# Kernel optimization log

Measured on AMD Instinct MI355X. Metric: run time of the kernel, lower is better.

## Reference

```python
import jax, jax.numpy as jnp
from jax import lax
import numpy as np

D_MODEL = 1024
BATCH = 4
SEQ = 4096
DEPTH = 2
DEC_BATCH = 128
DEC_SEQ = 4
PAST_LEN = 16384

HEAD_DIM = 64
SWA_Q_HEADS = 8
SWA_KV_HEADS = 2
SWA_GROUP = SWA_Q_HEADS // SWA_KV_HEADS
WINDOW = 128
ROPE_THETA = 10000.0
GLA_HEADS = 4
GLA_DK = 64
GLA_DV = 128
GLA_LOWRANK = 16
GLA_GATE_TEMP = 16.0
GLA_CHUNK = 64
MEM_LEN = 256
XA_HEADS = 4
XA_HEAD_DIM = 128
XA_W = XA_HEADS * XA_HEAD_DIM
D_FF = 2816
EPS = 1e-6

SWA_Q_W = SWA_Q_HEADS * HEAD_DIM
SWA_KV_W = SWA_KV_HEADS * HEAD_DIM
GLA_K_W = GLA_HEADS * GLA_DK
GLA_V_W = GLA_HEADS * GLA_DV
MIX_W = SWA_Q_W + GLA_V_W
_IN_WIDTHS = (SWA_Q_W, SWA_KV_W, SWA_KV_W, GLA_K_W, GLA_K_W, GLA_V_W, GLA_V_W, GLA_LOWRANK)
IN_W = sum(_IN_WIDTHS)
IN_SPLITS = tuple(int(s) for s in np.cumsum(_IN_WIDTHS)[:-1])


def rms_norm(x, g):
    xf = x.astype(jnp.float32)
    y = xf * lax.rsqrt(jnp.mean(xf * xf, axis=-1, keepdims=True) + EPS)
    return (y * g.astype(jnp.float32)).astype(x.dtype)


def rope(x, pos):
    half = x.shape[-1] // 2
    inv = ROPE_THETA ** (-jnp.arange(half, dtype=jnp.float32) / half)
    ang = pos.astype(jnp.float32)[:, None] * inv[None, :]
    cos = jnp.cos(ang)[None, :, None, :]
    sin = jnp.sin(ang)[None, :, None, :]
    xf = x.astype(jnp.float32)
    x1, x2 = xf[..., :half], xf[..., half:]
    return jnp.concatenate([x1 * cos - x2 * sin, x2 * cos + x1 * sin], axis=-1).astype(x.dtype)


def swiglu(x, wg, wu, wd):
    return (jax.nn.silu(x @ wg) * (x @ wu)) @ wd


def _swa_core(q, kc, vc, sinks, valid):
    s = jnp.einsum('bnqhgd,bnkhd->bnhgqk', q, kc, preferred_element_type=jnp.float32) * HEAD_DIM ** -0.5
    s = jnp.where(valid[None, :, None, None], s, -jnp.inf)
    sink = sinks.astype(jnp.float32).reshape(1, 1, SWA_KV_HEADS, SWA_GROUP, 1, 1)
    m = jnp.maximum(jnp.max(s, axis=-1, keepdims=True), sink)
    e = jnp.exp(s - m)
    pr = e / (jnp.sum(e, axis=-1, keepdims=True) + jnp.exp(sink - m))
    return jnp.einsum('bnhgqk,bnkhd->bnqhgd', pr.astype(vc.dtype), vc)


def swa_prompt(q, k, v, sinks):
    B, T, Hq, D = q.shape
    nb = T // WINDOW
    qb = q.reshape(B, nb, WINDOW, SWA_KV_HEADS, SWA_GROUP, D)

    def band(z):
        zb = z.reshape(B, nb, WINDOW, SWA_KV_HEADS, D)
        prev = jnp.concatenate([jnp.zeros_like(zb[:, :1]), zb[:, :-1]], axis=1)
        return jnp.concatenate([prev, zb], axis=2)

    i = jnp.arange(WINDOW)[:, None]
    j = jnp.arange(2 * WINDOW)[None, :]
    rel = WINDOW + i - j
    n = jnp.arange(nb)[:, None, None]
    valid = ((rel >= 0) & (rel < WINDOW))[None] & ((n > 0) | (j[None] >= WINDOW))
    o = _swa_core(qb, band(k), band(v), sinks, valid)
    return o.reshape(B, T, Hq * D)


def swa_decode(q, kcat, vcat, sinks):
    B, T, Hq, D = q.shape
    Tk = kcat.shape[1]
    i = jnp.arange(T)[:, None]
    j = jnp.arange(Tk)[None, :]
    rel = WINDOW + i - j
    valid = ((rel >= 0) & (rel < WINDOW))[None]
    o = _swa_core(q.reshape(B, 1, T, SWA_KV_HEADS, SWA_GROUP, D), kcat[:, None], vcat[:, None], sinks, valid)
    return o.reshape(B, T, Hq * D)


def gla_chunked(q, k, v, log_a, s0):
    B, T, H, DK = q.shape
    C = min(GLA_CHUNK, T)
    n = T // C

    def to_chunks(z):
        return z.reshape(B, n, C, H, z.shape[-1]).transpose(1, 0, 3, 2, 4)

    causal = jnp.tril(jnp.ones((C, C), dtype=bool))

    def step(S, inp):
        qc, kc, vc, gc = inp
        b = jnp.cumsum(gc, axis=-2)
        b_last = b[..., -1:, :]
        q_t = qc * jnp.exp(b)
        k_t = kc * jnp.exp(-b)
        A = jnp.where(causal, jnp.einsum('bhqd,bhkd->bhqk', q_t, k_t), 0.0)
        o = jnp.einsum('bhqd,bhdv->bhqv', q_t, S) + jnp.einsum('bhqk,bhkv->bhqv', A, vc)
        k_dec = kc * jnp.exp(b_last - b)
        S_new = jnp.exp(b_last)[..., 0, :, None] * S + jnp.einsum('bhkd,bhkv->bhdv', k_dec, vc)
        return S_new, o

    S, o = lax.scan(step, s0, (to_chunks(q), to_chunks(k), to_chunks(v), to_chunks(log_a)))
    o = o.transpose(1, 0, 3, 2, 4).reshape(B, T, H, v.shape[-1])
    return o, S


def hybrid_mix(h, pos, p, swa_cache, gla_state):
    B, T, _ = h.shape
    z = h @ p['w_in']
    q_s, k_s, v_s, q_g, k_g, v_g, g_g, lr = jnp.split(z, IN_SPLITS, axis=-1)
    q_s = rope(rms_norm(q_s.reshape(B, T, SWA_Q_HEADS, HEAD_DIM), p['swa_q_norm']), pos)
    k_s = rope(rms_norm(k_s.reshape(B, T, SWA_KV_HEADS, HEAD_DIM), p['swa_k_norm']), pos)
    v_s = v_s.reshape(B, T, SWA_KV_HEADS, HEAD_DIM)
    if swa_cache is None:
        a_out = swa_prompt(q_s, k_s, v_s, p['swa_sinks'])
        new_k, new_v = k_s[:, -WINDOW:], v_s[:, -WINDOW:]
    else:
        kcat = jnp.concatenate([swa_cache[0].astype(k_s.dtype), k_s], axis=1)
        vcat = jnp.concatenate([swa_cache[1].astype(v_s.dtype), v_s], axis=1)
        a_out = swa_decode(q_s, kcat, vcat, p['swa_sinks'])
        new_k, new_v = kcat[:, -WINDOW:], vcat[:, -WINDOW:]
    qf = q_g.reshape(B, T, GLA_HEADS, GLA_DK).astype(jnp.float32) * GLA_DK ** -0.5
    kf = k_g.reshape(B, T, GLA_HEADS, GLA_DK).astype(jnp.float32)
    vf = v_g.reshape(B, T, GLA_HEADS, GLA_DV).astype(jnp.float32)
    log_a = jax.nn.log_sigmoid((lr @ p['gla_w_gate'] + p['gla_b_gate']).astype(jnp.float32)) / GLA_GATE_TEMP
    log_a = log_a.reshape(B, T, GLA_HEADS, GLA_DK)
    if gla_state is None:
        s0 = jnp.zeros((B, GLA_HEADS, GLA_DK, GLA_DV), jnp.float32)
    else:
        s0 = gla_state.astype(jnp.float32)
    o, S = gla_chunked(qf, kf, vf, log_a, s0)
    o = rms_norm(o, p['gla_out_norm']).astype(h.dtype) * jax.nn.silu(g_g.reshape(B, T, GLA_HEADS, GLA_DV))
    mix = jnp.concatenate([a_out, o.reshape(B, T, GLA_V_W)], axis=-1) @ p['w_out']
    return mix, new_k, new_v, S.astype(h.dtype)


def mem_kv(mem, p):
    Bm, M, _ = mem.shape
    m = rms_norm(mem, p['mem_norm'])
    k = rms_norm((m @ p['xa_wk']).reshape(Bm, M, XA_HEADS, XA_HEAD_DIM), p['xa_k_norm'])
    v = (m @ p['xa_wv']).reshape(Bm, M, XA_HEADS, XA_HEAD_DIM)
    return k, v


def cross_attn(h, mk, mv, p):
    B, T, _ = h.shape
    q = rms_norm((h @ p['xa_wq']).reshape(B, T, XA_HEADS, XA_HEAD_DIM), p['xa_q_norm'])
    s = jnp.einsum('bqhd,bkhd->bhqk', q, mk.astype(q.dtype), preferred_element_type=jnp.float32) * XA_HEAD_DIM ** -0.5
    a = jax.nn.softmax(s, axis=-1).astype(h.dtype)
    o = jnp.einsum('bhqk,bkhd->bqhd', a, mv.astype(h.dtype)).reshape(B, T, XA_W)
    return o @ p['xa_wo']


def decoder_layer(x, pos, p, swa_cache, gla_state, mk, mv):
    x = x + 0.5 * swiglu(rms_norm(x, p['ffn1_norm']), p['ffn1_wg'], p['ffn1_wu'], p['ffn1_wd'])
    mix, nk, nv, S = hybrid_mix(rms_norm(x, p['mix_norm']), pos, p, swa_cache, gla_state)
    x = x + mix
    x = x + cross_attn(rms_norm(x, p['xa_norm']), mk, mv, p)
    x = x + 0.5 * swiglu(rms_norm(x, p['ffn2_norm']), p['ffn2_wg'], p['ffn2_wu'], p['ffn2_wd'])
    return x, nk, nv, S


def setup_inputs(seed: int = 0) -> dict:
    key = jax.random.key(seed)
    ks = iter(jax.random.split(key, 64))
    L = DEPTH

    def nrm(shape, scale=1.0):
        return jax.random.normal(next(ks), shape, jnp.float32) * scale

    def w(shape, fan_in):
        return nrm(shape, fan_in ** -0.5)

    def gain(shape):
        return 1.0 + nrm(shape, 0.02)

    return {
        'x_prompt': nrm((BATCH, SEQ, D_MODEL)),
        'x_sample': nrm((DEC_BATCH, DEC_SEQ, D_MODEL)),
        'cache_swa_k': nrm((L, DEC_BATCH, WINDOW, SWA_KV_HEADS, HEAD_DIM)),
        'cache_swa_v': nrm((L, DEC_BATCH, WINDOW, SWA_KV_HEADS, HEAD_DIM)),
        'state_gla': nrm((L, DEC_BATCH, GLA_HEADS, GLA_DK, GLA_DV)),
        'cache_mem_k': nrm((L, DEC_BATCH, MEM_LEN, XA_HEADS, XA_HEAD_DIM)),
        'cache_mem_v': nrm((L, DEC_BATCH, MEM_LEN, XA_HEADS, XA_HEAD_DIM)),
        'mem_prompt': nrm((BATCH, MEM_LEN, D_MODEL)),
        'ffn1_norm': gain((L, D_MODEL)),
        'ffn1_wg': w((L, D_MODEL, D_FF), D_MODEL),
        'ffn1_wu': w((L, D_MODEL, D_FF), D_MODEL),
        'ffn1_wd': w((L, D_FF, D_MODEL), D_FF),
        'mix_norm': gain((L, D_MODEL)),
        'w_in': w((L, D_MODEL, IN_W), D_MODEL),
        'swa_q_norm': gain((L, HEAD_DIM)),
        'swa_k_norm': gain((L, HEAD_DIM)),
        'swa_sinks': nrm((L, SWA_Q_HEADS), 0.5),
        'gla_w_gate': w((L, GLA_LOWRANK, GLA_K_W), GLA_LOWRANK),
        'gla_b_gate': nrm((L, GLA_K_W), 0.1),
        'gla_out_norm': gain((L, GLA_DV)),
        'w_out': w((L, MIX_W, D_MODEL), MIX_W),
        'xa_norm': gain((L, D_MODEL)),
        'mem_norm': gain((L, D_MODEL)),
        'xa_wq': w((L, D_MODEL, XA_W), D_MODEL),
        'xa_wk': w((L, D_MODEL, XA_W), D_MODEL),
        'xa_wv': w((L, D_MODEL, XA_W), D_MODEL),
        'xa_q_norm': gain((L, XA_HEAD_DIM)),
        'xa_k_norm': gain((L, XA_HEAD_DIM)),
        'xa_wo': w((L, XA_W, D_MODEL), XA_W),
        'ffn2_norm': gain((L, D_MODEL)),
        'ffn2_wg': w((L, D_MODEL, D_FF), D_MODEL),
        'ffn2_wu': w((L, D_MODEL, D_FF), D_MODEL),
        'ffn2_wd': w((L, D_FF, D_MODEL), D_FF),
    }


def reference(x_prompt, x_sample, cache_swa_k, cache_swa_v, state_gla, cache_mem_k, cache_mem_v,
              mem_prompt, ffn1_norm, ffn1_wg, ffn1_wu, ffn1_wd, mix_norm, w_in, swa_q_norm,
              swa_k_norm, swa_sinks, gla_w_gate, gla_b_gate, gla_out_norm, w_out, xa_norm, mem_norm,
              xa_wq, xa_wk, xa_wv, xa_q_norm, xa_k_norm, xa_wo, ffn2_norm, ffn2_wg, ffn2_wu, ffn2_wd):
    pos_p = jnp.arange(x_prompt.shape[1])
    pos_s = PAST_LEN + jnp.arange(x_sample.shape[1])
    yp, ys = x_prompt, x_sample
    kp_l, vp_l, sp_l, mkp_l, mvp_l, ks_l, vs_l, ss_l = [], [], [], [], [], [], [], []
    for l in range(DEPTH):
        p = {name: arr[l] for name, arr in (
            ('ffn1_norm', ffn1_norm), ('ffn1_wg', ffn1_wg), ('ffn1_wu', ffn1_wu), ('ffn1_wd', ffn1_wd),
            ('mix_norm', mix_norm), ('w_in', w_in), ('swa_q_norm', swa_q_norm), ('swa_k_norm', swa_k_norm),
            ('swa_sinks', swa_sinks), ('gla_w_gate', gla_w_gate), ('gla_b_gate', gla_b_gate),
# ... rest of the reference not shown
```

## Files before the change

### kernel.hip

```cpp
#include <hip/hip_runtime.h>
#include <hip/hip_cooperative_groups.h>
#include <cstdio>
#include <cstdint>
namespace cg = cooperative_groups;

#define LAS __attribute__((address_space(3)))
#define DI __device__ __forceinline__
typedef unsigned short bf16_t;
typedef short bf16x8 __attribute__((ext_vector_type(8)));
typedef float f32x4 __attribute__((ext_vector_type(4)));
typedef unsigned u32x4 __attribute__((ext_vector_type(4)));
typedef unsigned u32x2 __attribute__((ext_vector_type(2)));
typedef short v4i16_t __attribute__((ext_vector_type(4)));
#define MFMA16(a, b, c) __builtin_amdgcn_mfma_f32_16x16x32_bf16((a), (b), (c), 0, 0, 0)

constexpr int TP = 16384, TS = 512, T = TP + TS, DM = 1024, FF = 2816, SEQ = 4096;
constexpr int INWP = 2560;
constexpr float EPS = 1e-6f;
constexpr size_t O_Y = 0, O_KP = 17301504, O_VP = 17432576, O_GP = 17563648, O_MKP = 17825792, O_MVP = 18874368, O_KS = 19922944, O_VS = 24117248, O_GS = 28311552;
constexpr size_t al(size_t x) { return (x + 4095) & ~(size_t)4095; }
constexpr size_t WS_RSS = 0;
constexpr size_t WS_RSSM = al(WS_RSS + (size_t)9 * T * 4);
constexpr size_t WS_ROPE = al(WS_RSSM + 1024 * 4);
constexpr size_t WS_XB = al(WS_ROPE + (size_t)4100 * 32 * 8);
// ... 343 lines not shown
            }
    }
};

template <int D, int NKT, bool HAS_SINK>
DI void attn16(const bf16x8 (&qf)[D / 32], LAS unsigned char* Kl, int kpitch, LAS unsigned char* Vt, int vpitch, int key0, int jlo, int jhi,
               float scale, float sink, bf16_t* orow, bool wr_ok, int fr, int fq) {
    f32x4 s[NKT];
#pragma unroll
    for (int t = 0; t < NKT; ++t) {
        s[t] = (f32x4){0.f, 0.f, 0.f, 0.f};
#pragma unroll
        for (int ks = 0; ks < D / 32; ++ks) { const bf16x8 kf = *(const LAS bf16x8*)(Kl + (key0 + 16 * t + fr) * kpitch + (32 * ks + 8 * fq) * 2); s[t] = MFMA16(kf, qf[ks], s[t]); }
    }
    float m = -INFINITY;
#pragma unroll
    for (int t = 0; t < NKT; ++t)
#pragma unroll
        for (int r = 0; r < 4; ++r) { const int j = key0 + 16 * t + 4 * fq + r; const float v = (j >= jlo && j <= jhi) ? s[t][r] * scale : -INFINITY; s[t][r] = v; m = fmaxf(m, v); }
    m = fmaxf(m, __shfl_xor(m, 16)); m = fmaxf(m, __shfl_xor(m, 32));
    if (HAS_SINK) m = fmaxf(m, sink);
    if (m == -INFINITY) m = 0.f;
    float sum = 0.f;
#pragma unroll
    for (int t = 0; t < NKT; ++t)
#pragma unroll
        for (int r = 0; r < 4; ++r) { const float e = __expf(s[t][r] - m); s[t][r] = e; sum += e; }
    sum += __shfl_xor(sum, 16); sum += __shfl_xor(sum, 32);
    if (HAS_SINK) sum += __expf(sink - m);
    const float inv = sum > 0.f ? 1.f / sum : 0.f;
    f32x4 o[D / 16];
#pragma unroll
    for (int dt = 0; dt < D / 16; ++dt) o[dt] = (f32x4){0.f, 0.f, 0.f, 0.f};
#pragma unroll
    for (int kk = 0; kk < NKT / 2; ++kk) {
        u32x4 pw; pw.x = pk2(s[2 * kk][0] * inv, s[2 * kk][1] * inv); pw.y = pk2(s[2 * kk][2] * inv, s[2 * kk][3] * inv);
        pw.z = pk2(s[2 * kk + 1][0] * inv, s[2 * kk + 1][1] * inv); pw.w = pk2(s[2 * kk + 1][2] * inv, s[2 * kk + 1][3] * inv);
        const bf16x8 pf = __builtin_bit_cast(bf16x8, pw);
#pragma unroll
        for (int dt = 0; dt < D / 16; ++dt) {
            const LAS unsigned char* vp = Vt + (key0 + 32 * kk + 4 * fq + (fr >> 2)) * vpitch + 32 * dt + 8 * (fr & 3);
            const u32x2 lo = __builtin_bit_cast(u32x2, __builtin_amdgcn_ds_read_tr16_b64_v4i16((LAS v4i16_t*)vp));
            const u32x2 hi = __builtin_bit_cast(u32x2, __builtin_amdgcn_ds_read_tr16_b64_v4i16((LAS v4i16_t*)(vp + 16 * vpitch)));
            const bf16x8 vf = __builtin_bit_cast(bf16x8, (u32x4){lo.x, lo.y, hi.x, hi.y});
            o[dt] = MFMA16(vf, pf, o[dt]);
        }
    }
    if (wr_ok) {
#pragma unroll
        for (int dt = 0; dt < D / 16; ++dt) { u32x2 w; w.x = pk2(o[dt][0], o[dt][1]); w.y = pk2(o[dt][2], o[dt][3]); *(u32x2*)(orow + 16 * dt + 4 * fq) = w; }
    }
}

#define ATTN_SOFTMAX(S, JLO, JHI, INV) do { float m_ = -INFINITY; \
    _Pragma("unroll") for (int t = 0; t < NKT; ++t) _Pragma("unroll") for (int r = 0; r < 4; ++r) { const int j = key0 + 16 * t + 4 * fq + r; const float v = (j >= (JLO) && j <= (JHI)) ? S[t][r] * scale : -INFINITY; S[t][r] = v; m_ = fmaxf(m_, v); } \
    m_ = fmaxf(m_, __shfl_xor(m_, 16)); m_ = fmaxf(m_, __shfl_xor(m_, 32)); if (HAS_SINK) m_ = fmaxf(m_, sink); if (m_ == -INFINITY) m_ = 0.f; \
    float sum_ = 0.f; \
    _Pragma("unroll") for (int t = 0; t < NKT; ++t) _Pragma("unroll") for (int r = 0; r < 4; ++r) { const float e = __expf(S[t][r] - m_); S[t][r] = e; sum_ += e; } \
    sum_ += __shfl_xor(sum_, 16); sum_ += __shfl_xor(sum_, 32); if (HAS_SINK) sum_ += __expf(sink - m_); \
    INV = sum_ > 0.f ? 1.f / sum_ : 0.f; } while (0)
template <int D, int NKT, bool HAS_SINK>
DI void attn16x2(const bf16x8 (&qa)[D / 32], const bf16x8 (&qb)[D / 32], LAS unsigned char* Kl, int kpitch, LAS unsigned char* Vt, int vpitch, int key0,
                 int jloA, int jhiA, int jloB, int jhiB, float scale, float sink, bf16_t* orowA, bf16_t* orowB, int fr, int fq) {
    f32x4 sa[NKT], sb[NKT];
#pragma unroll
    for (int t = 0; t < NKT; ++t) {
        sa[t] = (f32x4){0.f, 0.f, 0.f, 0.f}; sb[t] = sa[t];
#pragma unroll
        for (int ks = 0; ks < D / 32; ++ks) { const bf16x8 kf = *(const LAS bf16x8*)(Kl + (key0 + 16 * t + fr) * kpitch + (32 * ks + 8 * fq) * 2); sa[t] = MFMA16(kf, qa[ks], sa[t]); sb[t] = MFMA16(kf, qb[ks], sb[t]); }
    }
    float inva, invb;
    ATTN_SOFTMAX(sa, jloA, jhiA, inva);
    ATTN_SOFTMAX(sb, jloB, jhiB, invb);
    f32x4 oa[D / 16], ob[D / 16];
#pragma unroll
    for (int dt = 0; dt < D / 16; ++dt) { oa[dt] = (f32x4){0.f, 0.f, 0.f, 0.f}; ob[dt] = oa[dt]; }
#pragma unroll
    for (int kk = 0; kk < NKT / 2; ++kk) {
        u32x4 pw; pw.x = pk2(sa[2 * kk][0] * inva, sa[2 * kk][1] * inva); pw.y = pk2(sa[2 * kk][2] * inva, sa[2 * kk][3] * inva);
        pw.z = pk2(sa[2 * kk + 1][0] * inva, sa[2 * kk + 1][1] * inva); pw.w = pk2(sa[2 * kk + 1][2] * inva, sa[2 * kk + 1][3] * inva);
        const bf16x8 pfa = __builtin_bit_cast(bf16x8, pw);
        pw.x = pk2(sb[2 * kk][0] * invb, sb[2 * kk][1] * invb); pw.y = pk2(sb[2 * kk][2] * invb, sb[2 * kk][3] * invb);
        pw.z = pk2(sb[2 * kk + 1][0] * invb, sb[2 * kk + 1][1] * invb); pw.w = pk2(sb[2 * kk + 1][2] * invb, sb[2 * kk + 1][3] * invb);
        const bf16x8 pfb = __builtin_bit_cast(bf16x8, pw);
#pragma unroll
        for (int dt = 0; dt < D / 16; ++dt) {
            const LAS unsigned char* vp = Vt + (key0 + 32 * kk + 4 * fq + (fr >> 2)) * vpitch + 32 * dt + 8 * (fr & 3);
            const u32x2 lo = __builtin_bit_cast(u32x2, __builtin_amdgcn_ds_read_tr16_b64_v4i16((LAS v4i16_t*)vp));
            const u32x2 hi = __builtin_bit_cast(u32x2, __builtin_amdgcn_ds_read_tr16_b64_v4i16((LAS v4i16_t*)(vp + 16 * vpitch)));
            const bf16x8 vf = __builtin_bit_cast(bf16x8, (u32x4){lo.x, lo.y, hi.x, hi.y});
            oa[dt] = MFMA16(vf, pfa, oa[dt]); ob[dt] = MFMA16(vf, pfb, ob[dt]);
        }
    }
#pragma unroll
    for (int dt = 0; dt < D / 16; ++dt) {
        u32x2 w; w.x = pk2(oa[dt][0], oa[dt][1]); w.y = pk2(oa[dt][2], oa[dt][3]); *(u32x2*)(orowA + 16 * dt + 4 * fq) = w;
        w.x = pk2(ob[dt][0], ob[dt][1]); w.y = pk2(ob[dt][2], ob[dt][3]); *(u32x2*)(orowB + 16 * dt + 4 * fq) = w;
    }
}

struct Params { const float* in[33]; float* out; unsigned char* ws; };

#define CAS __attribute__((address_space(4)))
struct Ctx {
    LAS unsigned char* lds; int tid, lane, wave, G, bx;
    const CAS Params* p; unsigned char* ws; float* out;
};

DI void thin_res_gemm(const Ctx& C, const bf16_t* A, const bf16_t* Bt, int K, float scale, float* rss_out, float* X) {
    const int fr = C.lane & 15, fq = C.lane >> 4;
    LAS float* part = (LAS float*)C.lds;
    bf16_t* XB = (bf16_t*)(C.ws + WS_XB);
    const int kw = K >> 3;
    for (int tile = C.bx; tile < 256; tile += C.G) {
        const int row0 = TP + (tile >> 4) * 32, n0 = (tile & 15) * 64;
        f32x4 acc[2][4];
#pragma unroll
        for (int mt = 0; mt < 2; ++mt)
#pragma unroll
            for (int nt = 0; nt < 4; ++nt) acc[mt][nt] = (f32x4){0.f, 0.f, 0.f, 0.f};
        const bf16_t* ap = A + (size_t)(row0 + fr) * K + C.wave * kw + 8 * fq;
        const bf16_t* bp = Bt + (size_t)(n0 + fr) * K + C.wave * kw + 8 * fq;
#pragma unroll 4
        for (int k = 0; k < kw; k += 32) {
            bf16x8 af[2], bfr[4];
#pragma unroll
            for (int mt = 0; mt < 2; ++mt) af[mt] = *(const bf16x8*)(ap + (size_t)(16 * mt) * K + k);
#pragma unroll
            for (int nt = 0; nt < 4; ++nt) bfr[nt] = *(const bf16x8*)(bp + (size_t)(16 * nt) * K + k);
#pragma unroll
            for (int mt = 0; mt < 2; ++mt)
#pragma unroll
                for (int nt = 0; nt < 4; ++nt) acc[mt][nt] = MFMA16(bfr[nt], af[mt], acc[mt][nt]);
        }
#pragma unroll
        for (int mt = 0; mt < 2; ++mt)
#pragma unroll
            for (int nt = 0; nt < 4; ++nt) *(LAS f32x4*)(part + ((C.wave * 32 + 16 * mt + fr) * 64 + 16 * nt + 4 * fq)) = acc[mt][nt];
        __syncthreads();
        {
            const int row = C.tid >> 4, c4 = C.tid & 15;
            f32x4 v = (f32x4){0.f, 0.f, 0.f, 0.f};
#pragma unroll
            for (int w = 0; w < 8; ++w) v = v + *(const LAS f32x4*)(part + ((w * 32 + row) * 64 + 4 * c4));
            bf16_t* xb = XB + (size_t)(row0 + row) * DM + n0 + 4 * c4;
            const u32x2 xo = *(const u32x2*)xb;
            f32x4 x = (f32x4){blo(xo.x), bhi(xo.x), blo(xo.y), bhi(xo.y)}; x = x + v * scale;
            if (X) *(f32x4*)(X + (size_t)(row0 + row) * DM + n0 + 4 * c4) = x;
            else {
                u32x2 w2; w2.x = pk2(x[0], x[1]); w2.y = pk2(x[2], x[3]); *(u32x2*)xb = w2;
                const float a0 = blo(w2.x), a1 = bhi(w2.x), a2 = blo(w2.y), a3 = bhi(w2.y);
                float ss = a0 * a0 + a1 * a1 + a2 * a2 + a3 * a3;
                ss += __shfl_xor(ss, 1); ss += __shfl_xor(ss, 2); ss += __shfl_xor(ss, 4); ss += __shfl_xor(ss, 8);
// ... 65 lines not shown
    float* RSS = (float*)(ws + WS_RSS);
    for (int r0 = gw; r0 < T + 1024; r0 += 2 * NGW) {
        const float* src[2]; float* df[2]; bf16_t* db[2]; float* rs[2]; f32x4 v[2][4];
#pragma unroll
        for (int q = 0; q < 2; ++q) {
            int r = r0 + q * NGW; if (r >= T + 1024) r = r0;
            if (r < T) { src[q] = (r < TP ? P.in[0] + (size_t)r * 1024 : P.in[1] + (size_t)(r - TP) * 1024); df[q] = nullptr; db[q] = (bf16_t*)(ws + WS_XB) + (size_t)r * 1024; rs[q] = RSS + r; }
            else { src[q] = P.in[7] + (size_t)(r - T) * 1024; df[q] = nullptr; db[q] = (bf16_t*)(ws + WS_MEMB) + (size_t)(r - T) * 1024; rs[q] = (float*)(ws + WS_RSSM) + (r - T); }
#pragma unroll
            for (int j = 0; j < 4; ++j) v[q][j] = *(const f32x4*)(src[q] + 256 * j + 4 * C.lane);
        }
#pragma unroll
        for (int q = 0; q < 2; ++q) {
            float ss = 0.f;
#pragma unroll
            for (int j = 0; j < 4; ++j) {
                const f32x4 x = v[q][j];
                ss += x[0] * x[0] + x[1] * x[1] + x[2] * x[2] + x[3] * x[3];
                if (df[q]) *(f32x4*)(df[q] + 256 * j + 4 * C.lane) = x;
                u32x2 w; w.x = pk2(x[0], x[1]); w.y = pk2(x[2], x[3]); *(u32x2*)(db[q] + 256 * j + 4 * C.lane) = w;
            }
#pragma unroll
            for (int o = 1; o < 64; o <<= 1) ss += __shfl_xor(ss, o);
            if (C.lane == 0) *rs[q] = ss;
        }
    }
    for (int i = C.bx * 512 + C.tid; i < 8 * T; i += C.G * 512) RSS[T + i] = 0.f;
    float2* rope = (float2*)(ws + WS_ROPE);
    for (int i = C.bx * 512 + C.tid; i < 4100 * 32; i += C.G * 512) {
        const int pidx = i >> 5, f = i & 31; const int pos = pidx < 4096 ? pidx : 16384 + (pidx - 4096);
        const float inv = powf(10000.f, -(float)f * (1.f / 32.f));
        const float ang = (float)pos * inv;
        const double a = (double)ang; const double nrev = rint(a * 0.15915494309189535); const float rr = (float)(a - nrev * 6.283185307179586);
        rope[i] = make_float2(cosf(rr), sinf(rr));
    }
}

DI void swa_prompt_unit(const Ctx& C, int l, int unit) {
    unsigned char* ws = C.ws;
    const int b = unit >> 6, n = (unit >> 1) & 31, kvh = unit & 1;
    const bf16_t* QS = (const bf16_t*)(ws + WS_QS); const bf16_t* KS = (const bf16_t*)(ws + WS_KS); const bf16_t* VS = (const bf16_t*)(ws + WS_VS); bf16_t* MIX = (bf16_t*)(ws + WS_MIX);
    LAS unsigned char* Kl = C.lds; LAS unsigned char* Vt = C.lds + 256 * 144;
    constexpr int KP = 144, VP = 144;
#pragma unroll
    for (int i = 0; i < 4; ++i) {
        const int key = (C.tid >> 3) + 64 * i, c8 = C.tid & 7; const int pos = (n - 1) * 128 + key;
        u32x4 kv = (u32x4){0u, 0u, 0u, 0u}, vv = kv;
        if (pos >= 0) { const size_t row = (size_t)b * SEQ + pos; kv = *(const u32x4*)(KS + row * 128 + kvh * 64 + 8 * c8); vv = *(const u32x4*)(VS + row * 128 + kvh * 64 + 8 * c8); }
        *(LAS u32x4*)(Kl + key * KP + c8 * 16) = kv; *(LAS u32x4*)(Vt + key * VP + c8 * 16) = vv;
    }
    __syncthreads();
    const int fr = C.lane & 15, fq = C.lane >> 4; const int g = C.wave >> 1, qh = C.wave & 1; const int head = kvh * 4 + g;
    const float sink = C.p->in[16][l * 8 + head];
    for (int gp = 0; gp < 2; ++gp) {
        const int iA = 64 * qh + 32 * gp + fr, iB = iA + 16; const size_t rowA = (size_t)b * SEQ + n * 128 + iA, rowB = rowA + 16;
        bf16x8 qa[2], qb[2];
#pragma unroll
        for (int ks = 0; ks < 2; ++ks) { qa[ks] = *(const bf16x8*)(QS + rowA * 512 + head * 64 + 32 * ks + 8 * fq); qb[ks] = *(const bf16x8*)(QS + rowB * 512 + head * 64 + 32 * ks + 8 * fq); }
        const int lo0 = n == 0 ? 128 : 0;
        attn16x2<64, 10, true>(qa, qb, Kl, KP, Vt, VP, 64 * qh + 32 * gp, max(iA + 1, lo0), iA + 128, max(iB + 1, lo0), iB + 128, 0.125f, sink,
                               MIX + rowA * 1024 + head * 64, MIX + rowB * 1024 + head * 64, fr, fq);
    }
    __syncthreads();
}

DI void swa_decode_unit(const Ctx& C, int l, int unit) {
    unsigned char* ws = C.ws; const CAS Params& P = *C.p;
    const int b = unit >> 1, kvh = unit & 1;
    const bf16_t* QS = (const bf16_t*)(ws + WS_QS); const bf16_t* KS = (const bf16_t*)(ws + WS_KS); const bf16_t* VS = (const bf16_t*)(ws + WS_VS); bf16_t* MIX = (bf16_t*)(ws + WS_MIX);
    constexpr int KP = 144, VP = 144;
    LAS unsigned char* Kl = C.lds; LAS unsigned char* Vt = C.lds + 160 * KP;
    for (int i = C.tid; i < (160 * KP + 160 * VP) / 16; i += 512) *(LAS u32x4*)(C.lds + i * 16) = (u32x4){0u, 0u, 0u, 0u};
    __syncthreads();
    const float* ck = P.in[2] + ((size_t)(l * 128 + b) * 128) * 128 + kvh * 64; const float* cv = P.in[3] + ((size_t)(l * 128 + b) * 128) * 128 + kvh * 64;
    float* ok = C.out + O_KS + ((size_t)(l * 128 + b) * 128) * 128 + kvh * 64; float* ov = C.out + O_VS + ((size_t)(l * 128 + b) * 128) * 128 + kvh * 64;
#pragma unroll
    for (int i = 0; i < 4; ++i) {
        const int key = (C.tid >> 4) + 32 * i, c16 = C.tid & 15;
        const f32x4 kv = *(const f32x4*)(ck + (size_t)key * 128 + 4 * c16), vv = *(const f32x4*)(cv + (size_t)key * 128 + 4 * c16);
        u32x2 w; w.x = pk2(kv[0], kv[1]); w.y = pk2(kv[2], kv[3]); *(LAS u32x2*)(Kl + key * KP + c16 * 8) = w;
        u32x2 wv; wv.x = pk2(vv[0], vv[1]); wv.y = pk2(vv[2], vv[3]); *(LAS u32x2*)(Vt + key * VP + c16 * 8) = wv;
        if (key >= 4) { *(f32x4*)(ok + (size_t)(key - 4) * 128 + 4 * c16) = kv; *(f32x4*)(ov + (size_t)(key - 4) * 128 + 4 * c16) = vv; }
    }
    if (C.tid < 32) {
        const int tt = C.tid >> 3, c8 = C.tid & 7; const size_t row = (size_t)TP + b * 4 + tt;
        const u32x4 kv = *(const u32x4*)(KS + row * 128 + kvh * 64 + 8 * c8), vv = *(const u32x4*)(VS + row * 128 + kvh * 64 + 8 * c8);
        *(LAS u32x4*)(Kl + (128 + tt) * KP + c8 * 16) = kv; *(LAS u32x4*)(Vt + (128 + tt) * VP + c8 * 16) = vv;
    }
    __syncthreads();
    if (C.wave == 0) {
        const int fr = C.lane & 15, fq = C.lane >> 4; const int g = fr >> 2, tt = fr & 3; const int head = kvh * 4 + g; const size_t row = (size_t)TP + b * 4 + tt;
        bf16x8 qf[2];
#pragma unroll
        for (int ks = 0; ks < 2; ++ks) qf[ks] = *(const bf16x8*)(QS + row * 512 + head * 64 + 32 * ks + 8 * fq);
        const float sink = P.in[16][l * 8 + head];
        attn16<64, 10, true>(qf, Kl, KP, Vt, VP, 0, tt + 1, tt + 128, 0.125f, sink, MIX + row * 1024 + head * 64, true, fr, fq);
    }
    __syncthreads();
}

DI void xattn_unit(const Ctx& C, int l, int unit) {
    unsigned char* ws = C.ws; const CAS Params& P = *C.p;
    constexpr int KP = 272, VP = 288;
    LAS unsigned char* Kl = C.lds; LAS unsigned char* Vt = C.lds + 256 * KP;
    const bool prompt = unit < 128;
    int b, h, qb = 0;
    if (prompt) { b = unit >> 5; h = (unit >> 3) & 3; qb = (unit & 7) * 2; } else { const int u = unit - 128; b = u >> 2; h = u & 3; }
    const float* ksrc; const float* vsrc; size_t kpitch;
    if (prompt) { ksrc = (const float*)(ws + WS_MKV) + (size_t)(b * 256) * 2048 + l * 1024 + h * 128; vsrc = ksrc + 512; kpitch = 2048; }
    else { ksrc = P.in[5] + ((size_t)(l * 128 + b) * 256) * 512 + h * 128; vsrc = P.in[6] + ((size_t)(l * 128 + b) * 256) * 512 + h * 128; kpitch = 512; }
    const int c4 = C.tid & 31;
    const f32x4 gk = *(const f32x4*)(P.in[27] + l * 128 + 4 * c4);
    const bool wout = prompt && qb == 0;
    float* omk = C.out + O_MKP + ((size_t)(l * 4 + b) * 256) * 512 + h * 128; float* omv = C.out + O_MVP + ((size_t)(l * 4 + b) * 256) * 512 + h * 128;
// ... 26 lines not shown
            for (int e = 0; e < 4; ++e) { qv[8 * ks + 2 * e] = blo(w[e]); qv[8 * ks + 2 * e + 1] = bhi(w[e]); }
        }
#pragma unroll
        for (int e = 0; e < 32; ++e) ss += qv[e] * qv[e];
        ss += __shfl_xor(ss, 16); ss += __shfl_xor(ss, 32);
        const float rq = rsqrtf(ss * (1.f / 128.f) + EPS);
        bf16x8 qf[4];
#pragma unroll
        for (int ks = 0; ks < 4; ++ks) {
            const f32x4 g0 = *(const f32x4*)(P.in[26] + l * 128 + 32 * ks + 8 * fq), g1 = *(const f32x4*)(P.in[26] + l * 128 + 32 * ks + 8 * fq + 4);
            u32x4 w; w.x = pk2(qv[8 * ks] * rq * g0[0], qv[8 * ks + 1] * rq * g0[1]); w.y = pk2(qv[8 * ks + 2] * rq * g0[2], qv[8 * ks + 3] * rq * g0[3]);
            w.z = pk2(qv[8 * ks + 4] * rq * g1[0], qv[8 * ks + 5] * rq * g1[1]); w.w = pk2(qv[8 * ks + 6] * rq * g1[2], qv[8 * ks + 7] * rq * g1[3]);
            qf[ks] = __builtin_bit_cast(bf16x8, w);
        }
        attn16<128, 16, false>(qf, Kl, KP, Vt, VP, 0, 0, 255, 0.08838834764831845f, 0.f, OX + row * 512 + h * 128, prompt || fr < 4, fr, fq);
    }
    __syncthreads();
}

DI void gla_a_phase(const Ctx& C, int l) {
    unsigned char* ws = C.ws; const CAS Params& P = *C.p;
    const bf16_t* ZG = (const bf16_t*)(ws + WS_ZG); const float* LR = (const float*)(ws + WS_LR);
    bf16_t* QT = (bf16_t*)(ws + WS_BCUM); bf16_t* KT = QT + (size_t)TP * 256; float* ST = (float*)(ws + WS_ST); bf16_t* VT = (bf16_t*)(ws + WS_VT); float* DEC = (float*)(ws + WS_DEC);
    LAS float* segsum = (LAS float*)C.lds;
    LAS unsigned char* KdT = C.lds + 2048;
    LAS unsigned char* VtL = C.lds + 2048 + 64 * 144;
    const int dk = C.tid & 63, seg = C.wave, tv = C.tid >> 3, dvs = C.tid & 7;
    int unit = C.bx; if (unit >= 1024) return;
    bf16_t kq[16]; u32x4 vw[2];
#define GLA_A_LOAD(u) do { const int bh_ = (u) >> 6, c_ = (u) & 63, b_ = bh_ >> 2, h_ = bh_ & 3; const size_t t0_ = (size_t)b_ * SEQ + c_ * 64; \
        _Pragma("unroll") for (int i = 0; i < 8; ++i) { kq[i] = ZG[(t0_ + 8 * seg + i) * 1536 + 256 + h_ * 64 + dk]; kq[8 + i] = ZG[(t0_ + 8 * seg + i) * 1536 + h_ * 64 + dk]; } \
        _Pragma("unroll") for (int x = 0; x < 2; ++x) vw[x] = *(const u32x4*)(ZG + (t0_ + tv) * 1536 + 512 + h_ * 128 + 16 * dvs + 8 * x); } while (0)
    GLA_A_LOAD(unit);
    int hcur = -1; float wg[16]; float bg = 0.f;
    for (; unit < 1024; unit += C.G) {
        const int bh = unit >> 6, c = unit & 63, b = bh >> 2, h = bh & 3; const size_t t0 = (size_t)b * SEQ + c * 64;
        if (h != hcur) { hcur = h;
#pragma unroll
            for (int r = 0; r < 16; ++r) wg[r] = P.in[17][(size_t)(l * 16 + r) * 256 + h * 64 + dk];
            bg = P.in[18][l * 256 + h * 64 + dk]; }
        float p[8];
        {
            float run = 0.f;
#pragma unroll
            for (int i = 0; i < 8; ++i) {
                const float* lr = LR + (t0 + 8 * seg + i) * 16; float x = bg;
#pragma unroll
                for (int r = 0; r < 16; ++r) x += lr[r] * wg[r];
                run += logsig(x) * (1.f / 16.f); p[i] = run;
            }
            segsum[seg * 64 + dk] = run;
        }
#pragma unroll
        for (int x = 0; x < 2; ++x) {
            const u32x4 w = vw[x];
#pragma unroll
            for (int e = 0; e < 4; ++e) { *(LAS unsigned short*)(VtL + (16 * dvs + 8 * x + 2 * e) * 144 + tv * 2) = (unsigned short)(w[e] & 0xffffu); *(LAS unsigned short*)(VtL + (16 * dvs + 8 * x + 2 * e + 1) * 144 + tv * 2) = (unsigned short)(w[e] >> 16); }
        }
        __syncthreads();
        {
            float off = 0.f, tot = 0.f;
#pragma unroll
            for (int s2 = 0; s2 < 8; ++s2) { const float v = segsum[s2 * 64 + dk]; tot += v; if (s2 < seg) off += v; }
#pragma unroll
            for (int i = 0; i < 8; ++i) {
                const int t = 8 * seg + i; const float bv = off + p[i];
                const float kraw = bf2f(kq[i]), qraw = bf2f(kq[8 + i]);
                const float kd = kraw * __expf(tot - bv);
                const unsigned qk = pk2(qraw * 0.125f * __expf(bv), kraw * __expf(-bv));
                QT[(t0 + t) * 256 + h * 64 + dk] = (bf16_t)(qk & 0xffffu); KT[(t0 + t) * 256 + h * 64 + dk] = (bf16_t)(qk >> 16);
                *(LAS unsigned short*)(KdT + dk * 144 + t * 2) = (unsigned short)(pk2(kd, 0.f) & 0xffffu);
            }
            if (seg == 0) DEC[unit * 64 + dk] = __expf(tot);
        }
        if (unit + C.G < 1024) GLA_A_LOAD(unit + C.G);
        __syncthreads();
        {
            const int dv = C.tid >> 2, part = C.tid & 3;
            const u32x4 a4 = *(const LAS u32x4*)(VtL + dv * 144 + part * 32), b4 = *(const LAS u32x4*)(VtL + dv * 144 + part * 32 + 16);
            bf16_t* d = VT + ((size_t)unit * 128 + dv) * 64 + part * 16; *(u32x4*)d = a4; *(u32x4*)(d + 8) = b4;
        }
        {
            const int fr = C.lane & 15, fq = C.lane >> 4, w = C.wave;
#pragma unroll
            for (int dkt = 0; dkt < 4; ++dkt) {
                f32x4 acc = (f32x4){0.f, 0.f, 0.f, 0.f};
#pragma unroll
                for (int ks = 0; ks < 2; ++ks) {
                    const bf16x8 kd = *(const LAS bf16x8*)(KdT + (16 * dkt + fr) * 144 + (32 * ks + 8 * fq) * 2);
                    const bf16x8 vt = *(const LAS bf16x8*)(VtL + (16 * w + fr) * 144 + (32 * ks + 8 * fq) * 2);
                    acc = MFMA16(kd, vt, acc);
                }
                *(f32x4*)(ST + ((size_t)unit * 128 + 16 * w + fr) * 64 + 16 * dkt + 4 * fq) = acc;
            }
        }
        __syncthreads();
    }
#undef GLA_A_LOAD
}

DI void gla_scan(const Ctx& C, int l) {
    unsigned char* ws = C.ws;
    const float* ST = (const float*)(ws + WS_ST); const float* DEC = (const float*)(ws + WS_DEC); bf16_t* STB = (bf16_t*)(ws + WS_STB);
    for (int e = C.bx * 512 + C.tid; e < 16 * 8192; e += C.G * 512) {
        const int bh = e >> 13, idx = e & 8191, dk = idx & 63, dv = idx >> 6;
        float S = 0.f;
        for (int c0 = 0; c0 < 64; c0 += 8) {
            float d[8], dc[8];
#pragma unroll
            for (int i = 0; i < 8; ++i) { const int unit = bh * 64 + c0 + i; d[i] = ST[(size_t)unit * 8192 + idx]; dc[i] = DEC[unit * 64 + dk]; }
#pragma unroll
            for (int i = 0; i < 8; ++i) { const int unit = bh * 64 + c0 + i; STB[(size_t)unit * 8192 + idx] = (bf16_t)(pk2(S, 0.f) & 0xffffu); S = dc[i] * S + d[i]; }
        }
        C.out[O_GP + ((size_t)(l * 16 + bh)) * 8192 + dk * 128 + dv] = S;
    }
}

DI void gla_c_wave(const Ctx& C, int l, int unit, int qt) {
    unsigned char* ws = C.ws; const CAS Params& P = *C.p;
    const int bh = unit >> 6, c = unit & 63, b = bh >> 2, h = bh & 3; const size_t t0 = (size_t)b * SEQ + c * 64;
    const bf16_t* ZG = (const bf16_t*)(ws + WS_ZG); const bf16_t* QT = (const bf16_t*)(ws + WS_BCUM); const bf16_t* KT = QT + (size_t)TP * 256; const bf16_t* STB = (const bf16_t*)(ws + WS_STB); const bf16_t* VT = (const bf16_t*)(ws + WS_VT);
    bf16_t* MIX = (bf16_t*)(ws + WS_MIX);
    const int fr = C.lane & 15, fq = C.lane >> 4;
    const size_t rq = t0 + 16 * qt + fr;
    bf16x8 qf[2];
#pragma unroll
    for (int ks = 0; ks < 2; ++ks) qf[ks] = *(const bf16x8*)(QT + rq * 256 + h * 64 + 32 * ks + 8 * fq);
    f32x4 a[4];
#pragma unroll
    for (int kt = 0; kt < 4; ++kt) {
        a[kt] = (f32x4){0.f, 0.f, 0.f, 0.f};
        if (kt <= qt) {
            const size_t rk = t0 + 16 * kt + fr;
#pragma unroll
            for (int ks = 0; ks < 2; ++ks) {
                const bf16x8 kf = *(const bf16x8*)(KT + rk * 256 + h * 64 + 32 * ks + 8 * fq);
                a[kt] = MFMA16(kf, qf[ks], a[kt]);
            }
#pragma unroll
            for (int r = 0; r < 4; ++r) if (16 * kt + 4 * fq + r > 16 * qt + fr) a[kt][r] = 0.f;
        }
    }
    bf16x8 pf[2];
#pragma unroll
    for (int kk = 0; kk < 2; ++kk) { u32x4 w; w.x = pk2(a[2 * kk][0], a[2 * kk][1]); w.y = pk2(a[2 * kk][2], a[2 * kk][3]); w.z = pk2(a[2 * kk + 1][0], a[2 * kk + 1][1]); w.w = pk2(a[2 * kk + 1][2], a[2 * kk + 1][3]); pf[kk] = __builtin_bit_cast(bf16x8, w); }
    f32x4 o[8]; float ss = 0.f;
#pragma unroll
    for (int dt = 0; dt < 8; ++dt) {
        f32x4 acc = (f32x4){0.f, 0.f, 0.f, 0.f};
        const size_t vrow = ((size_t)unit * 128 + 16 * dt + fr) * 64;
#pragma unroll
        for (int kk = 0; kk < 2; ++kk) {
            if (2 * kk <= qt) {
                const bf16_t* vp = VT + vrow + 32 * kk + 4 * fq; const u32x2 lo = *(const u32x2*)vp, hi = *(const u32x2*)(vp + 16);
                acc = MFMA16(__builtin_bit_cast(bf16x8, (u32x4){lo.x, lo.y, hi.x, hi.y}), pf[kk], acc);
            }
        }
#pragma unroll
        for (int ks = 0; ks < 2; ++ks) {
            const bf16x8 sf = *(const bf16x8*)(STB + vrow + 32 * ks + 8 * fq);
            acc = MFMA16(sf, qf[ks], acc);
        }
        o[dt] = acc; ss += acc[0] * acc[0] + acc[1] * acc[1] + acc[2] * acc[2] + acc[3] * acc[3];
    }
    ss += __shfl_xor(ss, 16); ss += __shfl_xor(ss, 32);
    const float rn = rsqrtf(ss * (1.f / 128.f) + EPS);
#pragma unroll
    for (int dt = 0; dt < 8; ++dt) {
        const f32x4 gn = *(const f32x4*)(P.in[19] + l * 128 + 16 * dt + 4 * fq);
        const u32x2 gw = *(const u32x2*)(ZG + rq * 1536 + 1024 + h * 128 + 16 * dt + 4 * fq);
        const float g0 = blo(gw.x), g1 = bhi(gw.x), g2 = blo(gw.y), g3 = bhi(gw.y);
        u32x2 w; w.x = pk2(o[dt][0] * rn * gn[0] * silu(g0), o[dt][1] * rn * gn[1] * silu(g1)); w.y = pk2(o[dt][2] * rn * gn[2] * silu(g2), o[dt][3] * rn * gn[3] * silu(g3));
        *(u32x2*)(MIX + rq * 1024 + 512 + h * 128 + 16 * dt + 4 * fq) = w;
    }
}

DI void gla_c_phase(const Ctx& C, int l) {
    unsigned char* ws = C.ws; const CAS Params& P = *C.p;
    const bf16_t* ZG = (const bf16_t*)(ws + WS_ZG); const bf16_t* QT = (const bf16_t*)(ws + WS_BCUM); const bf16_t* KT = QT + (size_t)TP * 256; const bf16_t* STB = (const bf16_t*)(ws + WS_STB); const bf16_t* VT = (const bf16_t*)(ws + WS_VT);
    bf16_t* MIX = (bf16_t*)(ws + WS_MIX);
    constexpr int PB = 144, U_BYTES = (64 + 128 + 128) * PB;
    const int fr = C.lane & 15, fq = C.lane >> 4, us = C.wave >> 2, qt = C.wave & 3;
    for (int pr = C.bx; pr < 512; pr += C.G) {
#pragma unroll
        for (int uu = 0; uu < 2; ++uu) {
            const int unit = 2 * pr + uu; const int bh = unit >> 6, c = unit & 63, b = bh >> 2, h = bh & 3; const size_t t0 = (size_t)b * SEQ + c * 64;
            LAS unsigned char* base = C.lds + uu * U_BYTES;
            { const int row = C.tid >> 3, c8 = C.tid & 7; *(LAS u32x4*)(base + row * PB + c8 * 16) = *(const u32x4*)(KT + (t0 + row) * 256 + h * 64 + 8 * c8); }
#pragma unroll
            for (int i = 0; i < 2; ++i) {
                const int row = (C.tid >> 3) + 64 * i, c8 = C.tid & 7;
                *(LAS u32x4*)(base + (64 + row) * PB + c8 * 16) = *(const u32x4*)(STB + ((size_t)unit * 128 + row) * 64 + 8 * c8);
                *(LAS u32x4*)(base + (192 + row) * PB + c8 * 16) = *(const u32x4*)(VT + ((size_t)unit * 128 + row) * 64 + 8 * c8);
            }
        }
        const int unit = 2 * pr + us; const int bh = unit >> 6, c = unit & 63, b = bh >> 2, h = bh & 3; const size_t t0 = (size_t)b * SEQ + c * 64;
        const size_t rq = t0 + 16 * qt + fr;
        bf16x8 qf[2];
#pragma unroll
        for (int ks = 0; ks < 2; ++ks) qf[ks] = *(const bf16x8*)(QT + rq * 256 + h * 64 + 32 * ks + 8 * fq);
        __syncthreads();
        LAS unsigned char* Kl = C.lds + us * U_BYTES; LAS unsigned char* Sl = Kl + 64 * PB; LAS unsigned char* Vl = Kl + 192 * PB;
        f32x4 a[4];
#pragma unroll
        for (int kt = 0; kt < 4; ++kt) {
            a[kt] = (f32x4){0.f, 0.f, 0.f, 0.f};
            if (kt <= qt) {
#pragma unroll
                for (int ks = 0; ks < 2; ++ks) {
                    const bf16x8 kf = *(const LAS bf16x8*)(Kl + (16 * kt + fr) * PB + (32 * ks + 8 * fq) * 2);
                    a[kt] = MFMA16(kf, qf[ks], a[kt]);
                }
#pragma unroll
                for (int r = 0; r < 4; ++r) if (16 * kt + 4 * fq + r > 16 * qt + fr) a[kt][r] = 0.f;
            }
        }
        bf16x8 pf[2];
#pragma unroll
        for (int kk = 0; kk < 2; ++kk) { u32x4 w; w.x = pk2(a[2 * kk][0], a[2 * kk][1]); w.y = pk2(a[2 * kk][2], a[2 * kk][3]); w.z = pk2(a[2 * kk + 1][0], a[2 * kk + 1][1]); w.w = pk2(a[2 * kk + 1][2], a[2 * kk + 1][3]); pf[kk] = __builtin_bit_cast(bf16x8, w); }
        f32x4 o[8]; float ss = 0.f;
#pragma unroll
        for (int dt = 0; dt < 8; ++dt) {
            f32x4 acc = (f32x4){0.f, 0.f, 0.f, 0.f};
#pragma unroll
            for (int kk = 0; kk < 2; ++kk) {
                if (2 * kk <= qt) {
                    const LAS unsigned char* vp = Vl + (16 * dt + fr) * PB + (32 * kk + 4 * fq) * 2; const u32x2 lo = *(const LAS u32x2*)vp, hi = *(const LAS u32x2*)(vp + 32);
                    acc = MFMA16(__builtin_bit_cast(bf16x8, (u32x4){lo.x, lo.y, hi.x, hi.y}), pf[kk], acc);
                }
            }
#pragma unroll
            for (int ks = 0; ks < 2; ++ks) {
                const bf16x8 sf = *(const LAS bf16x8*)(Sl + (16 * dt + fr) * PB + (32 * ks + 8 * fq) * 2);
                acc = MFMA16(sf, qf[ks], acc);
            }
            o[dt] = acc; ss += acc[0] * acc[0] + acc[1] * acc[1] + acc[2] * acc[2] + acc[3] * acc[3];
        }
        ss += __shfl_xor(ss, 16); ss += __shfl_xor(ss, 32);
        const float rn = rsqrtf(ss * (1.f / 128.f) + EPS);
#pragma unroll
        for (int dt = 0; dt < 8; ++dt) {
            const f32x4 gn = *(const f32x4*)(P.in[19] + l * 128 + 16 * dt + 4 * fq);
            const u32x2 gw = *(const u32x2*)(ZG + rq * 1536 + 1024 + h * 128 + 16 * dt + 4 * fq);
            const float g0 = blo(gw.x), g1 = bhi(gw.x), g2 = blo(gw.y), g3 = bhi(gw.y);
            u32x2 w; w.x = pk2(o[dt][0] * rn * gn[0] * silu(g0), o[dt][1] * rn * gn[1] * silu(g1)); w.y = pk2(o[dt][2] * rn * gn[2] * silu(g2), o[dt][3] * rn * gn[3] * silu(g3));
            *(u32x2*)(MIX + rq * 1024 + 512 + h * 128 + 16 * dt + 4 * fq) = w;
        }
        __syncthreads();
    }
}

DI void gla_decode_unit(const Ctx& C, int l, int unit) {
    unsigned char* ws = C.ws; const CAS Params& P = *C.p;
    const int b = unit >> 2, h = unit & 3; const size_t rb = (size_t)TP + b * 4;
    const bf16_t* ZG = (const bf16_t*)(ws + WS_ZG); const float* LR = (const float*)(ws + WS_LR); bf16_t* MIX = (bf16_t*)(ws + WS_MIX);
    LAS float* la = (LAS float*)C.lds;
    LAS float* qr = la + 256;
    LAS float* kr = qr + 256;
    LAS float* qe = kr + 256;
    LAS float* ke = qe + 256;
    LAS float* Am = ke + 256;
    LAS float* red = Am + 16;
    LAS float* opart = red + 8;
    if (C.tid < 256) {
        const int tt = C.tid >> 6, dk = C.tid & 63; float x = P.in[18][l * 256 + h * 64 + dk];
        const f32x4 l0 = *(const f32x4*)(LR + (rb + tt) * 16), l1 = *(const f32x4*)(LR + (rb + tt) * 16 + 4), l2 = *(const f32x4*)(LR + (rb + tt) * 16 + 8), l3 = *(const f32x4*)(LR + (rb + tt) * 16 + 12);
        const float* wg = P.in[17] + (size_t)(l * 16) * 256 + h * 64 + dk;
#pragma unroll
        for (int r = 0; r < 4; ++r) { x += l0[r] * wg[r * 256] + l1[r] * wg[(4 + r) * 256] + l2[r] * wg[(8 + r) * 256] + l3[r] * wg[(12 + r) * 256]; }
        la[tt * 64 + dk] = logsig(x) * (1.f / 16.f);
        qr[tt * 64 + dk] = bf2f(ZG[(rb + tt) * 1536 + h * 64 + dk]); kr[tt * 64 + dk] = bf2f(ZG[(rb + tt) * 1536 + 256 + h * 64 + dk]);
    }
    __syncthreads();
    if (C.tid < 64) { float run = 0.f;
#pragma unroll
        for (int tt = 0; tt < 4; ++tt) { run += la[tt * 64 + C.tid]; la[tt * 64 + C.tid] = run; } }
    __syncthreads();
    if (C.tid < 256) {
        const int tt = C.tid >> 6, dk = C.tid & 63; const float bt = la[tt * 64 + dk], b3 = la[3 * 64 + dk];
        qe[tt * 64 + dk] = 0.125f * qr[tt * 64 + dk] * __expf(bt); ke[tt * 64 + dk] = kr[tt * 64 + dk] * __expf(b3 - bt);
// ... 148 lines not shown
```

Before: 1.965 ms.

## Use transposed LDS reads for GLA V/Kd and simplify SWA prompt attention

```diff
diff --git a/kernel.hip b/kernel.hip
--- a/kernel.hip
+++ b/kernel.hip
@@ -419,53 +419,6 @@
     }
 }
 
-#define ATTN_SOFTMAX(S, JLO, JHI, INV) do { float m_ = -INFINITY; \
-    _Pragma("unroll") for (int t = 0; t < NKT; ++t) _Pragma("unroll") for (int r = 0; r < 4; ++r) { const int j = key0 + 16 * t + 4 * fq + r; const float v = (j >= (JLO) && j <= (JHI)) ? S[t][r] * scale : -INFINITY; S[t][r] = v; m_ = fmaxf(m_, v); } \
-    m_ = fmaxf(m_, __shfl_xor(m_, 16)); m_ = fmaxf(m_, __shfl_xor(m_, 32)); if (HAS_SINK) m_ = fmaxf(m_, sink); if (m_ == -INFINITY) m_ = 0.f; \
-    float sum_ = 0.f; \
-    _Pragma("unroll") for (int t = 0; t < NKT; ++t) _Pragma("unroll") for (int r = 0; r < 4; ++r) { const float e = __expf(S[t][r] - m_); S[t][r] = e; sum_ += e; } \
-    sum_ += __shfl_xor(sum_, 16); sum_ += __shfl_xor(sum_, 32); if (HAS_SINK) sum_ += __expf(sink - m_); \
-    INV = sum_ > 0.f ? 1.f / sum_ : 0.f; } while (0)
-template <int D, int NKT, bool HAS_SINK>
-DI void attn16x2(const bf16x8 (&qa)[D / 32], const bf16x8 (&qb)[D / 32], LAS unsigned char* Kl, int kpitch, LAS unsigned char* Vt, int vpitch, int key0,
-                 int jloA, int jhiA, int jloB, int jhiB, float scale, float sink, bf16_t* orowA, bf16_t* orowB, int fr, int fq) {
-    f32x4 sa[NKT], sb[NKT];
-#pragma unroll
-    for (int t = 0; t < NKT; ++t) {
-        sa[t] = (f32x4){0.f, 0.f, 0.f, 0.f}; sb[t] = sa[t];
-#pragma unroll
-        for (int ks = 0; ks < D / 32; ++ks) { const bf16x8 kf = *(const LAS bf16x8*)(Kl + (key0 + 16 * t + fr) * kpitch + (32 * ks + 8 * fq) * 2); sa[t] = MFMA16(kf, qa[ks], sa[t]); sb[t] = MFMA16(kf, qb[ks], sb[t]); }
-    }
-    float inva, invb;
-    ATTN_SOFTMAX(sa, jloA, jhiA, inva);
-    ATTN_SOFTMAX(sb, jloB, jhiB, invb);
-    f32x4 oa[D / 16], ob[D / 16];
-#pragma unroll
-    for (int dt = 0; dt < D / 16; ++dt) { oa[dt] = (f32x4){0.f, 0.f, 0.f, 0.f}; ob[dt] = oa[dt]; }
-#pragma unroll
-    for (int kk = 0; kk < NKT / 2; ++kk) {
-        u32x4 pw; pw.x = pk2(sa[2 * kk][0] * inva, sa[2 * kk][1] * inva); pw.y = pk2(sa[2 * kk][2] * inva, sa[2 * kk][3] * inva);
-        pw.z = pk2(sa[2 * kk + 1][0] * inva, sa[2 * kk + 1][1] * inva); pw.w = pk2(sa[2 * kk + 1][2] * inva, sa[2 * kk + 1][3] * inva);
-        const bf16x8 pfa = __builtin_bit_cast(bf16x8, pw);
-        pw.x = pk2(sb[2 * kk][0] * invb, sb[2 * kk][1] * invb); pw.y = pk2(sb[2 * kk][2] * invb, sb[2 * kk][3] * invb);
-        pw.z = pk2(sb[2 * kk + 1][0] * invb, sb[2 * kk + 1][1] * invb); pw.w = pk2(sb[2 * kk + 1][2] * invb, sb[2 * kk + 1][3] * invb);
-        const bf16x8 pfb = __builtin_bit_cast(bf16x8, pw);
-#pragma unroll
-        for (int dt = 0; dt < D / 16; ++dt) {
-            const LAS unsigned char* vp = Vt + (key0 + 32 * kk + 4 * fq + (fr >> 2)) * vpitch + 32 * dt + 8 * (fr & 3);
-            const u32x2 lo = __builtin_bit_cast(u32x2, __builtin_amdgcn_ds_read_tr16_b64_v4i16((LAS v4i16_t*)vp));
-            const u32x2 hi = __builtin_bit_cast(u32x2, __builtin_amdgcn_ds_read_tr16_b64_v4i16((LAS v4i16_t*)(vp + 16 * vpitch)));
-            const bf16x8 vf = __builtin_bit_cast(bf16x8, (u32x4){lo.x, lo.y, hi.x, hi.y});
-            oa[dt] = MFMA16(vf, pfa, oa[dt]); ob[dt] = MFMA16(vf, pfb, ob[dt]);
-        }
-    }
-#pragma unroll
-    for (int dt = 0; dt < D / 16; ++dt) {
-        u32x2 w; w.x = pk2(oa[dt][0], oa[dt][1]); w.y = pk2(oa[dt][2], oa[dt][3]); *(u32x2*)(orowA + 16 * dt + 4 * fq) = w;
-        w.x = pk2(ob[dt][0], ob[dt][1]); w.y = pk2(ob[dt][2], ob[dt][3]); *(u32x2*)(orowB + 16 * dt + 4 * fq) = w;
-    }
-}
-
 struct Params { const float* in[33]; float* out; unsigned char* ws; };
 
 #define CAS __attribute__((address_space(4)))
@@ -637,14 +590,13 @@
     __syncthreads();
     const int fr = C.lane & 15, fq = C.lane >> 4; const int g = C.wave >> 1, qh = C.wave & 1; const int head = kvh * 4 + g;
     const float sink = C.p->in[16][l * 8 + head];
-    for (int gp = 0; gp < 2; ++gp) {
-        const int iA = 64 * qh + 32 * gp + fr, iB = iA + 16; const size_t rowA = (size_t)b * SEQ + n * 128 + iA, rowB = rowA + 16;
-        bf16x8 qa[2], qb[2];
-#pragma unroll
-        for (int ks = 0; ks < 2; ++ks) { qa[ks] = *(const bf16x8*)(QS + rowA * 512 + head * 64 + 32 * ks + 8 * fq); qb[ks] = *(const bf16x8*)(QS + rowB * 512 + head * 64 + 32 * ks + 8 * fq); }
-        const int lo0 = n == 0 ? 128 : 0;
-        attn16x2<64, 10, true>(qa, qb, Kl, KP, Vt, VP, 64 * qh + 32 * gp, max(iA + 1, lo0), iA + 128, max(iB + 1, lo0), iB + 128, 0.125f, sink,
-                               MIX + rowA * 1024 + head * 64, MIX + rowB * 1024 + head * 64, fr, fq);
+    for (int grp = 0; grp < 4; ++grp) {
+        const int i = 64 * qh + 16 * grp + fr; const size_t row = (size_t)b * SEQ + n * 128 + i;
+        bf16x8 qf[2];
+#pragma unroll
+        for (int ks = 0; ks < 2; ++ks) qf[ks] = *(const bf16x8*)(QS + row * 512 + head * 64 + 32 * ks + 8 * fq);
+        const int jlo = max(i + 1, n == 0 ? 128 : 0), jhi = i + 128;
+        attn16<64, 12, true>(qf, Kl, KP, Vt, VP, 64 * qh, jlo, jhi, 0.125f, sink, MIX + row * 1024 + head * 64, true, fr, fq);
     }
     __syncthreads();
 }
@@ -777,11 +729,7 @@
             segsum[seg * 64 + dk] = run;
         }
 #pragma unroll
-        for (int x = 0; x < 2; ++x) {
-            const u32x4 w = vw[x];
-#pragma unroll
-            for (int e = 0; e < 4; ++e) { *(LAS unsigned short*)(VtL + (16 * dvs + 8 * x + 2 * e) * 144 + tv * 2) = (unsigned short)(w[e] & 0xffffu); *(LAS unsigned short*)(VtL + (16 * dvs + 8 * x + 2 * e + 1) * 144 + tv * 2) = (unsigned short)(w[e] >> 16); }
-        }
+        for (int x = 0; x < 2; ++x) *(LAS u32x4*)(VtL + tv * 288 + (16 * dvs + 8 * x) * 2) = vw[x];
         __syncthreads();
         {
             float off = 0.f, tot = 0.f;
@@ -794,27 +742,32 @@
                 const float kd = kraw * __expf(tot - bv);
                 const unsigned qk = pk2(qraw * 0.125f * __expf(bv), kraw * __expf(-bv));
                 QT[(t0 + t) * 256 + h * 64 + dk] = (bf16_t)(qk & 0xffffu); KT[(t0 + t) * 256 + h * 64 + dk] = (bf16_t)(qk >> 16);
-                *(LAS unsigned short*)(KdT + dk * 144 + t * 2) = (unsigned short)(pk2(kd, 0.f) & 0xffffu);
+                *(LAS unsigned short*)(KdT + t * 144 + dk * 2) = (unsigned short)(pk2(kd, 0.f) & 0xffffu);
             }
             if (seg == 0) DEC[unit * 64 + dk] = __expf(tot);
         }
         if (unit + C.G < 1024) GLA_A_LOAD(unit + C.G);
         __syncthreads();
         {
-            const int dv = C.tid >> 2, part = C.tid & 3;
-            const u32x4 a4 = *(const LAS u32x4*)(VtL + dv * 144 + part * 32), b4 = *(const LAS u32x4*)(VtL + dv * 144 + part * 32 + 16);
-            bf16_t* d = VT + ((size_t)unit * 128 + dv) * 64 + part * 16; *(u32x4*)d = a4; *(u32x4*)(d + 8) = b4;
-        }
-        {
             const int fr = C.lane & 15, fq = C.lane >> 4, w = C.wave;
+            bf16x8 vt[2];
+#pragma unroll
+            for (int ks = 0; ks < 2; ++ks) {
+                const LAS unsigned char* vp = VtL + (32 * ks + 8 * fq + (fr >> 2)) * 288 + 32 * w + 8 * (fr & 3);
+                const u32x2 lo = __builtin_bit_cast(u32x2, __builtin_amdgcn_ds_read_tr16_b64_v4i16((LAS v4i16_t*)vp));
+                const u32x2 hi = __builtin_bit_cast(u32x2, __builtin_amdgcn_ds_read_tr16_b64_v4i16((LAS v4i16_t*)(vp + 4 * 288)));
+                vt[ks] = __builtin_bit_cast(bf16x8, (u32x4){lo.x, lo.y, hi.x, hi.y});
+            }
 #pragma unroll
             for (int dkt = 0; dkt < 4; ++dkt) {
                 f32x4 acc = (f32x4){0.f, 0.f, 0.f, 0.f};
 #pragma unroll
                 for (int ks = 0; ks < 2; ++ks) {
-                    const bf16x8 kd = *(const LAS bf16x8*)(KdT + (16 * dkt + fr) * 144 + (32 * ks + 8 * fq) * 2);
-                    const bf16x8 vt = *(const LAS bf16x8*)(VtL + (16 * w + fr) * 144 + (32 * ks + 8 * fq) * 2);
-                    acc = MFMA16(kd, vt, acc);
+                    const LAS unsigned char* kp = KdT + (32 * ks + 8 * fq + (fr >> 2)) * 144 + 32 * dkt + 8 * (fr & 3);
+                    const u32x2 lo = __builtin_bit_cast(u32x2, __builtin_amdgcn_ds_read_tr16_b64_v4i16((LAS v4i16_t*)kp));
+                    const u32x2 hi = __builtin_bit_cast(u32x2, __builtin_amdgcn_ds_read_tr16_b64_v4i16((LAS v4i16_t*)(kp + 4 * 144)));
+                    const bf16x8 kd = __builtin_bit_cast(bf16x8, (u32x4){lo.x, lo.y, hi.x, hi.y});
+                    acc = MFMA16(kd, vt[ks], acc);
                 }
                 *(f32x4*)(ST + ((size_t)unit * 128 + 16 * w + fr) * 64 + 16 * dkt + 4 * fq) = acc;
             }
@@ -916,7 +869,8 @@
             for (int i = 0; i < 2; ++i) {
                 const int row = (C.tid >> 3) + 64 * i, c8 = C.tid & 7;
                 *(LAS u32x4*)(base + (64 + row) * PB + c8 * 16) = *(const u32x4*)(STB + ((size_t)unit * 128 + row) * 64 + 8 * c8);
-                *(LAS u32x4*)(base + (192 + row) * PB + c8 * 16) = *(const u32x4*)(VT + ((size_t)unit * 128 + row) * 64 + 8 * c8);
+                const int vr = (C.tid >> 4) + 32 * i, c16 = C.tid & 15;
+                *(LAS u32x4*)(base + 192 * PB + vr * 288 + c16 * 16) = *(const u32x4*)(ZG + (t0 + vr) * 1536 + 512 + h * 128 + 8 * c16);
             }
         }
         const int unit = 2 * pr + us; const int bh = unit >> 6, c = unit & 63, b = bh >> 2, h = bh & 3; const size_t t0 = (size_t)b * SEQ + c * 64;
@@ -950,7 +904,9 @@
 #pragma unroll
             for (int kk = 0; kk < 2; ++kk) {
                 if (2 * kk <= qt) {
-                    const LAS unsigned char* vp = Vl + (16 * dt + fr) * PB + (32 * kk + 4 * fq) * 2; const u32x2 lo = *(const LAS u32x2*)vp, hi = *(const LAS u32x2*)(vp + 32);
+                    const LAS unsigned char* vp = Vl + (32 * kk + 4 * fq + (fr >> 2)) * 288 + 32 * dt + 8 * (fr & 3);
+                    const u32x2 lo = __builtin_bit_cast(u32x2, __builtin_amdgcn_ds_read_tr16_b64_v4i16((LAS v4i16_t*)vp));
+                    const u32x2 hi = __builtin_bit_cast(u32x2, __builtin_amdgcn_ds_read_tr16_b64_v4i16((LAS v4i16_t*)(vp + 16 * 288)));
                     acc = MFMA16(__builtin_bit_cast(bf16x8, (u32x4){lo.x, lo.y, hi.x, hi.y}), pf[kk], acc);
                 }
             }
```

New measurement: 1.939 ms. About the same (-1.3%).
